# Kernel optimization log

Measured on AMD Instinct MI355X. Metric: run time of the kernel, lower is better.

## Reference

```python
import jax, jax.numpy as jnp
from jax import lax
import numpy as np

D_MODEL = 1024
BATCH = 4
SEQ = 4096
DEPTH = 2
DEC_BATCH = 32
DEC_SEQ = 64
PAST_LEN = 1024

CHUNK = 64
N_META = 16
MIX_W = D_MODEL
CONV_W = MIX_W // 4
CONV_K = 3
MLA_HEADS = 8
QK_NOPE = 64
QK_ROPE = 32
V_DIM = 64
MLA_W = MLA_HEADS * V_DIM
Q_LORA = 256
KV_LORA = 128
RWKV_HEAD = 64
RWKV_W = MIX_W - CONV_W - MLA_W
RWKV_HEADS = RWKV_W // RWKV_HEAD
DECAY_LORA = 64
ICLR_LORA = 64
SHIFT_W = 3 * RWKV_W + DECAY_LORA + ICLR_LORA
IN_SPLITS = (CONV_W, CONV_W, CONV_W, CONV_W, Q_LORA, KV_LORA, QK_ROPE, MLA_W, SHIFT_W, RWKV_W)
IN_TOTAL = sum(IN_SPLITS)
IN_OFFSETS = tuple(np.cumsum(IN_SPLITS)[:-1].tolist())
RWKV_OFFSETS = (RWKV_W, 2 * RWKV_W, 3 * RWKV_W, 3 * RWKV_W + DECAY_LORA)
ROPE_BASE = 10000.0
RMS_EPS = 1e-6
GN_EPS = 64e-5
QBLOCK = 128
NEG = -1e30
FAR_CHUNK = 2 ** 30


def rmsnorm(x, g):
    xf = x.astype(jnp.float32)
    y = xf * lax.rsqrt(jnp.mean(xf * xf, axis=-1, keepdims=True) + RMS_EPS)
    return (y * g.astype(jnp.float32)).astype(x.dtype)


def rope(x, pos):
    half = x.shape[-1] // 2
    inv = ROPE_BASE ** (-jnp.arange(half, dtype=jnp.float32) * 2.0 / x.shape[-1])
    ang = pos.astype(jnp.float32)[:, None] * inv[None, :]
    cos = jnp.cos(ang)[None, :, None, :]
    sin = jnp.sin(ang)[None, :, None, :]
    xf = x.astype(jnp.float32)
    x1, x2 = xf[..., :half], xf[..., half:]
    return jnp.concatenate([x1 * cos - x2 * sin, x1 * sin + x2 * cos], axis=-1).astype(x.dtype)


def chunk_attention(q_nope, q_rope, k_nope, k_rope, v, q_chunk, k_chunk):
    scale = (QK_NOPE + QK_ROPE) ** -0.5

    def block(args):
        qn, qr, qc = args
        s = (jnp.einsum('bqhd,bkhd->bhqk', qn, k_nope).astype(jnp.float32)
             + jnp.einsum('bqhr,bkr->bhqk', qr, k_rope).astype(jnp.float32)) * scale
        vis = k_chunk[None, :] <= qc[:, None]
        s = jnp.where(vis[None, None], s, NEG)
        p = jax.nn.softmax(s, axis=-1).astype(v.dtype)
        return jnp.einsum('bhqk,bkhd->bqhd', p, v)

    b, sq = q_nope.shape[:2]
    if sq <= QBLOCK:
        return block((q_nope, q_rope, q_chunk))
    nb = -(-sq // QBLOCK)
    pad = nb * QBLOCK - sq

    def blocks(t):
        t = jnp.pad(t, ((0, 0), (0, pad), (0, 0), (0, 0)))
        return jnp.moveaxis(t.reshape(b, nb, QBLOCK, *t.shape[2:]), 1, 0)

    qc = jnp.pad(q_chunk, (0, pad), constant_values=FAR_CHUNK).reshape(nb, QBLOCK)
    out = lax.map(block, (blocks(q_nope), blocks(q_rope), qc))
    out = jnp.moveaxis(out, 0, 1).reshape(b, nb * QBLOCK, *out.shape[3:])
    return out[:, :sq]


def rwkv7_scan(r, w, k, v, kk, a, s0):
    def step(s, inp):
        r_t, w_t, k_t, v_t, kk_t, a_t = inp
        sa = jnp.einsum('bhvk,bhk->bhv', s, -kk_t)
        s = (s * w_t[:, :, None, :] + sa[..., None] * (kk_t * a_t)[:, :, None, :]
             + v_t[..., None] * k_t[:, :, None, :])
        return s, jnp.einsum('bhvk,bhk->bhv', s, r_t)

    xs = tuple(jnp.moveaxis(t, 1, 0) for t in (r, w, k, v, kk, a))
    s, ys = lax.scan(step, s0, xs)
    return jnp.moveaxis(ys, 0, 1), s


def hybrid_layer(x, pos, q_chunk, past_chunk, ckv_past, krope_past, conv_st, shift_st, wkv_st,
                 norm_g, w_in, conv_w, q_norm_g, w_uq, kv_norm_g, w_ukv, shift_mu,
                 decay_w0, decay_w2, iclr_a0, iclr_a2, key_kk, key_ka, bonus_rk,
                 lnx_w, lnx_b, w_out):
    b, t = x.shape[:2]
    h = rmsnorm(x, norm_g)
    z = h @ w_in
    xin, bg, cg, ga, cq, ckv, kr, gb, zc, gc = jnp.split(z, IN_OFFSETS, axis=-1)

    u = cg * xin
    u_ext = jnp.concatenate([conv_st.astype(u.dtype), u], axis=1)
    conv = sum(conv_w[j] * u_ext[:, j:j + t] for j in range(CONV_K))
    y_a = bg * conv * jax.nn.silu(ga)
    new_conv = u_ext[:, -(CONV_K - 1):]

    q = (rmsnorm(cq, q_norm_g) @ w_uq).reshape(b, t, MLA_HEADS, QK_NOPE + QK_ROPE)
    q_nope = q[..., :QK_NOPE]
    q_rope = rope(q[..., QK_NOPE:], pos)
    ckv_n = rmsnorm(ckv, kv_norm_g)
    kr_r = rope(kr[:, :, None, :], pos)[:, :, 0]
    ckv_all = jnp.concatenate([ckv_past.astype(ckv_n.dtype), ckv_n], axis=1)
    kr_all = jnp.concatenate([krope_past.astype(kr_r.dtype), kr_r], axis=1)
    sk = ckv_all.shape[1]
    kv = (ckv_all @ w_ukv).reshape(b, sk, MLA_HEADS, QK_NOPE + V_DIM)
    k_chunk = jnp.concatenate([past_chunk, q_chunk])
    o = chunk_attention(q_nope, q_rope, kv[..., :QK_NOPE], kr_all, kv[..., QK_NOPE:],
                        q_chunk, k_chunk)
    y_b = o.reshape(b, t, MLA_W) * jax.nn.silu(gb)

    prev = jnp.concatenate([shift_st[:, None].astype(zc.dtype), zc[:, :-1]], axis=1)
    zs = zc + (prev - zc) * shift_mu
    r, k, v, wl, al = jnp.split(zs, RWKV_OFFSETS, axis=-1)
    w_log = -jax.nn.softplus(-(decay_w0 + jnp.tanh(wl) @ decay_w2).astype(jnp.float32)) - 0.5
    decay = jnp.exp(-jnp.exp(w_log))
    a = jax.nn.sigmoid((iclr_a0 + al @ iclr_a2).astype(jnp.float32))
    heads = lambda m: m.astype(jnp.float32).reshape(b, t, RWKV_HEADS, RWKV_HEAD)
    per_head = lambda p: p.astype(jnp.float32).reshape(RWKV_HEADS, RWKV_HEAD)
    r, k, v, decay, a = heads(r), heads(k), heads(v), heads(decay), heads(a)
    kk = k * per_head(key_kk)
    kk = kk / jnp.maximum(jnp.sqrt(jnp.sum(kk * kk, axis=-1, keepdims=True)), 1e-12)
    k = k * (1.0 + (a - 1.0) * per_head(key_ka))
    ys, s_new = rwkv7_scan(r, decay, k, v, kk, a, wkv_st.astype(jnp.float32))
    mu = jnp.mean(ys, axis=-1, keepdims=True)
    var = jnp.mean(jnp.square(ys - mu), axis=-1, keepdims=True)
    yn = (ys - mu) * lax.rsqrt(var + GN_EPS) * per_head(lnx_w) + per_head(lnx_b)
    yn = yn + jnp.sum(r * k * per_head(bonus_rk), axis=-1, keepdims=True) * v
    y_c = yn.reshape(b, t, RWKV_W).astype(x.dtype) * jax.nn.silu(gc)
    new_shift = zc[:, -1]

    y = jnp.concatenate([y_a, y_b, y_c], axis=-1) @ w_out
    return x + y, ckv_n, kr_r, new_conv, new_shift, s_new.astype(wkv_st.dtype)


def setup_inputs(seed: int = 0) -> dict:
    key = jax.random.key(seed)
    ks = jax.random.split(key, 32)
    f32 = jnp.float32
    nrm = lambda kk, shape, s: jax.random.normal(kk, shape, f32) * s
    return {
        'x_prompt': nrm(ks[0], (BATCH, SEQ, D_MODEL), 1.0),
        'x_sample': nrm(ks[1], (DEC_BATCH, DEC_SEQ, D_MODEL), 1.0),
        'cache_ckv': nrm(ks[2], (DEPTH, DEC_BATCH, PAST_LEN, KV_LORA), 1.0),
        'cache_krope': nrm(ks[3], (DEPTH, DEC_BATCH, PAST_LEN, QK_ROPE), 1.0),
        'state_conv': nrm(ks[4], (DEPTH, DEC_BATCH, CONV_K - 1, CONV_W), 1.0),
        'state_shift': nrm(ks[5], (DEPTH, DEC_BATCH, SHIFT_W), 1.0),
        'state_wkv': nrm(ks[6], (DEPTH, DEC_BATCH, RWKV_HEADS, RWKV_HEAD, RWKV_HEAD), 0.5),
        'meta_tokens': nrm(ks[7], (N_META, D_MODEL), 1.0),
        'norm_g': 1.0 + nrm(ks[8], (DEPTH, D_MODEL), 0.02),
        'w_in': nrm(ks[9], (DEPTH, D_MODEL, IN_TOTAL), D_MODEL ** -0.5),
        'conv_w': nrm(ks[10], (DEPTH, CONV_K, CONV_W), CONV_K ** -0.5),
        'q_norm_g': 1.0 + nrm(ks[11], (DEPTH, Q_LORA), 0.02),
        'w_uq': nrm(ks[12], (DEPTH, Q_LORA, MLA_HEADS * (QK_NOPE + QK_ROPE)), Q_LORA ** -0.5),
        'kv_norm_g': 1.0 + nrm(ks[13], (DEPTH, KV_LORA), 0.02),
        'w_ukv': nrm(ks[14], (DEPTH, KV_LORA, MLA_HEADS * (QK_NOPE + V_DIM)), KV_LORA ** -0.5),
        'shift_mu': jax.random.uniform(ks[15], (DEPTH, SHIFT_W), f32),
        'decay_w0': -1.0 + nrm(ks[16], (DEPTH, RWKV_W), 0.5),
        'decay_w2': nrm(ks[17], (DEPTH, DECAY_LORA, RWKV_W), 0.1 * DECAY_LORA ** -0.5),
        'iclr_a0': nrm(ks[18], (DEPTH, RWKV_W), 0.1),
        'iclr_a2': nrm(ks[19], (DEPTH, ICLR_LORA, RWKV_W), 0.1 * ICLR_LORA ** -0.5),
        'key_kk': 0.85 + nrm(ks[20], (DEPTH, RWKV_W), 0.05),
        'key_ka': 1.0 + nrm(ks[21], (DEPTH, RWKV_W), 0.05),
        'bonus_rk': nrm(ks[22], (DEPTH, RWKV_W), 0.1),
        'lnx_w': 1.0 + nrm(ks[23], (DEPTH, RWKV_W), 0.02),
        'lnx_b': nrm(ks[24], (DEPTH, RWKV_W), 0.02),
        'w_out': nrm(ks[25], (DEPTH, MIX_W, D_MODEL), (2.0 * DEPTH * MIX_W) ** -0.5),
        'final_g': 1.0 + nrm(ks[26], (D_MODEL,), 0.02),
    }


def stack_states(outs):
    return tuple(jnp.stack([o[i] for o in outs]) for i in range(5))


def reference(x_prompt, x_sample, cache_ckv, cache_krope, state_conv, state_shift, state_wkv,
              meta_tokens, norm_g, w_in, conv_w, q_norm_g, w_uq, kv_norm_g, w_ukv, shift_mu,
              decay_w0, decay_w2, iclr_a0, iclr_a2, key_kk, key_ka, bonus_rk, lnx_w, lnx_b,
              w_out, final_g):
    dt = x_prompt.dtype
    bp = x_prompt.shape[0]
    meta = jnp.broadcast_to(meta_tokens.astype(dt)[None], (bp, N_META, D_MODEL))
    hp = jnp.concatenate([meta, x_prompt], axis=1)
    tp = hp.shape[1]
    pos_p = jnp.arange(tp, dtype=jnp.int32)
    chunk_p = jnp.where(pos_p < N_META, -1, (pos_p - N_META) // CHUNK).astype(jnp.int32)
    past_chunk_p = jnp.zeros((0,), jnp.int32)
    ckv0 = jnp.zeros((bp, 0, KV_LORA), dt)
    kr0 = jnp.zeros((bp, 0, QK_ROPE), dt)
    conv0 = jnp.zeros((bp, CONV_K - 1, CONV_W), dt)
    shift0 = jnp.zeros((bp, SHIFT_W), dt)
    wkv0 = jnp.zeros((bp, RWKV_HEADS, RWKV_HEAD, RWKV_HEAD), dt)

    hs = x_sample
    ts = x_sample.shape[1]
    past = cache_ckv.shape[2]
    pos_s = past + jnp.arange(ts, dtype=jnp.int32)
    chunk_s = jnp.full((ts,), past // CHUNK, jnp.int32)
    past_chunk_s = jnp.arange(past, dtype=jnp.int32) // CHUNK

    outs_p, outs_s = [], []
    for l in range(DEPTH):
        lw = tuple(p[l] for p in (norm_g, w_in, conv_w, q_norm_g, w_uq, kv_norm_g, w_ukv,
                                   shift_mu, decay_w0, decay_w2, iclr_a0, iclr_a2, key_kk,
                                   key_ka, bonus_rk, lnx_w, lnx_b, w_out))
        hp, *st_p = hybrid_layer(hp, pos_p, chunk_p, past_chunk_p, ckv0, kr0, conv0, shift0,
                                 wkv0, *lw)
        hs, *st_s = hybrid_layer(hs, pos_s, chunk_s, past_chunk_s, cache_ckv[l], cache_krope[l],
                                 state_conv[l], state_shift[l], state_wkv[l], *lw)
        outs_p.append(st_p)
        outs_s.append(st_s)

    y_prompt = rmsnorm(hp[:, N_META:], final_g)
    y_sample = rmsnorm(hs, final_g)
    ckv_p, kr_p, conv_p, shift_p, wkv_p = stack_states(outs_p)
    ckv_s, kr_s, conv_s, shift_s, wkv_s = stack_states(outs_s)
    return (y_prompt, y_sample, ckv_p, kr_p, conv_p, shift_p, wkv_p,
            ckv_s, kr_s, conv_s, shift_s, wkv_s)
```

## Files before the change

kernel.hip:

```cpp
#include <hip/hip_runtime.h>
#include <cstdio>
#include <cstdint>
#include <type_traits>

typedef unsigned short bf16_t;
typedef short bf16x8 __attribute__((ext_vector_type(8)));
typedef float f32x4 __attribute__((ext_vector_type(4)));
typedef float f32x16 __attribute__((ext_vector_type(16)));
#define DEV __device__ __forceinline__
#define LAUNDER(x) asm volatile("" : "+v"(x))

constexpr int D = 1024;
constexpr int PT = 4112;
constexpr int NPR = 4 * PT;
constexpr int NSM = 32 * 64;
constexpr int NT = NPR + NSM;
constexpr int NTP = 18560;
constexpr int ZL = 1792;
constexpr int ZE = 1312;
constexpr int ZE_CQ = 0, ZE_CKV = 256, ZE_KR = 384, ZE_ZC = 416;
constexpr int ZL_XIN = 0, ZL_BG = 256, ZL_CG = 512, ZL_GA = 768, ZL_GB = 1024, ZL_GC = 1536;
constexpr int INP = 3200;
constexpr int KVR = 16512;
constexpr int NRW_P = 4 * 65 * 4;
constexpr int NRW = NRW_P + 32 * 4;
constexpr int RW_BYTES = 49152;
constexpr float RMS_EPS = 1e-6f;
constexpr float GN_EPS = 64e-5f;
constexpr int LDS_BYTES = 79872;

struct Prm {
  const float *x_prompt, *x_sample, *cache_ckv, *cache_krope, *state_conv, *state_shift, *state_wkv, *meta, *norm_g, *w_in,
      *conv_w, *q_norm_g, *w_uq, *kv_norm_g, *w_ukv, *shift_mu, *decay_w0, *decay_w2, *iclr_a0, *iclr_a2, *key_kk, *key_ka,
      *bonus_rk, *lnx_w, *lnx_b, *w_out, *final_g;
  float *y_prompt, *y_sample, *ckv_p, *kr_p, *conv_p, *shift_p, *wkv_p, *ckv_s, *kr_s, *conv_s, *shift_s, *wkv_s;
  unsigned* ctl;
  bf16_t *Wb_in, *Wb_uq, *Wb_ukv, *Wb_out, *dw2T, *ia2T;
  float *ropec, *ropes, *ssq_x, *ssq_q, *ssq_kv, *rkb, *xmeta;
  bf16_t *zE, *zL, *xb, *Kn, *Vt, *Kr;
  char* rw;
};

DEV float bf2f(bf16_t b) { return __uint_as_float((unsigned)b << 16); }
DEV float bflo(unsigned u) { return __uint_as_float(u << 16); }
DEV float bfhi(unsigned u) { return __uint_as_float(u & 0xffff0000u); }
typedef __bf16 hbf16x2_t __attribute__((ext_vector_type(2)));
typedef float hf32x2_t __attribute__((ext_vector_type(2)));
DEV unsigned pk2(float a, float b) { hf32x2_t f = {a, b}; hbf16x2_t r = __builtin_convertvector(f, hbf16x2_t); return __builtin_bit_cast(unsigned, r); }
DEV bf16_t f2bf(float f) { return (bf16_t)(pk2(f, 0.f) & 0xffffu); }
DEV uint2 pk4(float a, float b, float c, float d) { uint2 r; r.x = pk2(a, b); r.y = pk2(c, d); return r; }
DEV float sigmoid_(float x) { return 1.f / (1.f + __expf(-x)); }
DEV float silu_(float x) { return x / (1.f + __expf(-x)); }
DEV float wave_sum(float v) {
#pragma unroll
  for (int o = 1; o < 64; o <<= 1) v += __shfl_xor(v, o);
  return v;
}
DEV f32x16 mfma32(bf16x8 a, bf16x8 b, f32x16 c) { return __builtin_amdgcn_mfma_f32_32x32x16_bf16(a, b, c, 0, 0, 0); }
DEV f32x4 mfma16(bf16x8 a, bf16x8 b, f32x4 c) { return __builtin_amdgcn_mfma_f32_16x16x32_bf16(a, b, c, 0, 0, 0); }
DEV bf16x8 mk8(unsigned a, unsigned b, unsigned c, unsigned d) { uint4 u; u.x = a; u.y = b; u.z = c; u.w = d; return __builtin_bit_cast(bf16x8, u); }
DEV bf16x8 mk8(uint4 u) { return __builtin_bit_cast(bf16x8, u); }
DEV f32x16 zero16() { f32x16 z; for (int i = 0; i < 16; ++i) z[i] = 0.f; return z; }

DEV float* xrow_ptr(const Prm& p, int R) {
  if (R < NPR) { int s = R / PT, q = R - s * PT; return q < 16 ? p.xmeta + (size_t)(s * 16 + q) * D : p.y_prompt + ((size_t)s * 4096 + (q - 16)) * D; }
  return p.y_sample + (size_t)(R - NPR) * D;
}
DEV const float* xin_ptr(const Prm& p, int R) {
  if (R < NPR) { int s = R / PT, q = R - s * PT; return q < 16 ? p.meta + (size_t)q * D : p.x_prompt + ((size_t)s * 4096 + (q - 16)) * D; }
  return p.x_sample + (size_t)(R - NPR) * D;
}
// ... 274 lines not shown
      for (int g = 0; g < 2; ++g) {
        const int col = nb + 32 * g + 8 * fq;
        const uint4 xi = *(const uint4*)(xr + col);
        float v[8] = {bflo(xi.x), bfhi(xi.x), bflo(xi.y), bfhi(xi.y), bflo(xi.z), bfhi(xi.z), bflo(xi.w), bfhi(xi.w)};
#pragma unroll
        for (int j = 0; j < 4; ++j) { v[j] += acc[mi][2 * g][j]; v[4 + j] += acc[mi][2 * g + 1][j]; }
#pragma unroll
        for (int j = 0; j < 8; ++j) ss += v[j] * v[j];
        if (ok) { uint4 o; o.x = pk2(v[0], v[1]); o.y = pk2(v[2], v[3]); o.z = pk2(v[4], v[5]); o.w = pk2(v[6], v[7]); *(uint4*)(xr + col) = o; }
      }
      ss += __shfl_xor(ss, 16); ss += __shfl_xor(ss, 32);
      if (fq == 0 && ok) atomicAdd(p.ssq_x + (L + 1) * NTP + m, ss);
    }
  }
};

DEV void kv_prep_row(const Prm& p, int L, int R, int half, bool valid, bf16_t* At_row  ) {
  const int Rl = valid ? R : 0;
  const bf16_t* zr = p.zE + (size_t)Rl * ZE;
  const float rstd = rsqrtf(p.ssq_kv[L * NTP + Rl] * (1.f / 128.f) + RMS_EPS);
  float* outc; float* outk;
  if (Rl < NPR) { const int s = Rl / PT, q = Rl - s * PT; outc = p.ckv_p + (((size_t)L * 4 + s) * PT + q) * 128; outk = p.kr_p + (((size_t)L * 4 + s) * PT + q) * 32; }
  else { const int j = Rl - NPR; outc = p.ckv_s + ((size_t)L * NSM + j) * 128; outk = p.kr_s + ((size_t)L * NSM + j) * 32; }
  const float* g = p.kv_norm_g + L * 128 + 64 * half;
#pragma unroll
  for (int c8 = 0; c8 < 8; ++c8) {
    const uint4 u = *(const uint4*)(zr + ZE_CKV + 64 * half + 8 * c8);
    const float4 g0 = *(const float4*)(g + 8 * c8), g1 = *(const float4*)(g + 8 * c8 + 4);
    float4 y0, y1;
    y0.x = bflo(u.x) * rstd * g0.x; y0.y = bfhi(u.x) * rstd * g0.y; y0.z = bflo(u.y) * rstd * g0.z; y0.w = bfhi(u.y) * rstd * g0.w;
    y1.x = bflo(u.z) * rstd * g1.x; y1.y = bfhi(u.z) * rstd * g1.y; y1.z = bflo(u.w) * rstd * g1.z; y1.w = bfhi(u.w) * rstd * g1.w;
    if (valid) { *(float4*)(outc + 64 * half + 8 * c8) = y0; *(float4*)(outc + 64 * half + 8 * c8 + 4) = y1; }
    if (At_row) { uint4 o; o.x = pk2(y0.x, y0.y); o.y = pk2(y0.z, y0.w); o.z = pk2(y1.x, y1.y); o.w = pk2(y1.z, y1.w); *(uint4*)(At_row + 64 * half + 8 * c8) = o; }
    if (c8 & 1) __builtin_amdgcn_sched_barrier(0);
  }
  if (half == 0) {
    const int pos = pos_of(Rl);
#pragma unroll
    for (int c8 = 0; c8 < 2; ++c8) {
      const uint4 u = *(const uint4*)(zr + ZE_KR + 8 * c8), v = *(const uint4*)(zr + ZE_KR + 16 + 8 * c8);
      const float x1[8] = {bflo(u.x), bfhi(u.x), bflo(u.y), bfhi(u.y), bflo(u.z), bfhi(u.z), bflo(u.w), bfhi(u.w)};
      const float x2[8] = {bflo(v.x), bfhi(v.x), bflo(v.y), bfhi(v.y), bflo(v.z), bfhi(v.z), bflo(v.w), bfhi(v.w)};
      float y1[8], y2[8];
#pragma unroll
      for (int e = 0; e < 8; ++e) {
        const float cs = p.ropec[pos * 16 + 8 * c8 + e], sn = p.ropes[pos * 16 + 8 * c8 + e];
        y1[e] = x1[e] * cs - x2[e] * sn; y2[e] = x1[e] * sn + x2[e] * cs;
      }
      if (valid) {
        float4 o;
        o.x = y1[0]; o.y = y1[1]; o.z = y1[2]; o.w = y1[3]; *(float4*)(outk + 8 * c8) = o;
        o.x = y1[4]; o.y = y1[5]; o.z = y1[6]; o.w = y1[7]; *(float4*)(outk + 8 * c8 + 4) = o;
        o.x = y2[0]; o.y = y2[1]; o.z = y2[2]; o.w = y2[3]; *(float4*)(outk + 16 + 8 * c8) = o;
        o.x = y2[4]; o.y = y2[5]; o.z = y2[6]; o.w = y2[7]; *(float4*)(outk + 16 + 8 * c8 + 4) = o;
        if (Rl < NPR) {
          uint4 q; q.x = pk2(y1[0], y1[1]); q.y = pk2(y1[2], y1[3]); q.z = pk2(y1[4], y1[5]); q.w = pk2(y1[6], y1[7]); *(uint4*)(p.Kr + (size_t)Rl * 32 + 8 * c8) = q;
          q.x = pk2(y2[0], y2[1]); q.y = pk2(y2[2], y2[3]); q.z = pk2(y2[4], y2[5]); q.w = pk2(y2[6], y2[7]); *(uint4*)(p.Kr + (size_t)Rl * 32 + 16 + 8 * c8) = q;
        }
      }
    }
  }
}
DEV void kvproj_item(const Prm& p, int L, int mt, char* lds) {
  int tid = threadIdx.x; LAUNDER(tid);
  const int lane = tid & 63, w = __builtin_amdgcn_readfirstlane(tid >> 6), wr = w >> 1, wc = w & 1, l31 = lane & 31, hh = lane >> 5;
  bf16_t* At = (bf16_t*)lds;
  bf16_t* Bs = At + 128 * 136;
  {
    const int r = tid >> 1, half = tid & 1, R = mt * 128 + r;
    kv_prep_row(p, L, R, half, R < NPR, At + r * 136);
  }
  for (int h = 0; h < 8; ++h) {
    __syncthreads();
    {
      const bf16_t* wsrc = p.Wb_ukv + ((size_t)L * 1024 + h * 128) * 128;
#pragma unroll
      for (int i = 0; i < 8; ++i) { const int id = tid + 256 * i, row = id >> 4, cc = id & 15; *(uint4*)(Bs + row * 136 + cc * 8) = *(const uint4*)(wsrc + row * 128 + cc * 8); }
    }
    __syncthreads();
    f32x16 acc[2][2];
#pragma unroll
    for (int i = 0; i < 2; ++i)
#pragma unroll
      for (int j = 0; j < 2; ++j) acc[i][j] = zero16();
    const bf16_t* as = At + (wr * 64 + l31) * 136 + hh * 8;
    const bf16_t* bs = Bs + (wc * 64 + l31) * 136 + hh * 8;
    if (wc == 0) {
#pragma unroll 2
      for (int ks = 0; ks < 8; ++ks) {
        const bf16x8 a0 = *(const bf16x8*)(as + ks * 16), a1 = *(const bf16x8*)(as + 32 * 136 + ks * 16);
// ... 16 lines not shown
        const bf16x8 a0 = *(const bf16x8*)(as + ks * 16), a1 = *(const bf16x8*)(as + 32 * 136 + ks * 16);
        const bf16x8 b0 = *(const bf16x8*)(bs + ks * 16), b1 = *(const bf16x8*)(bs + 32 * 136 + ks * 16);
        acc[0][0] = mfma32(a0, b0, acc[0][0]); acc[0][1] = mfma32(a0, b1, acc[0][1]);
        acc[1][0] = mfma32(a1, b0, acc[1][0]); acc[1][1] = mfma32(a1, b1, acc[1][1]);
      }
#pragma unroll
      for (int j = 0; j < 2; ++j) {
        const int d = 32 * j + l31;
#pragma unroll
        for (int i = 0; i < 2; ++i)
#pragma unroll
          for (int G = 0; G < 4; ++G) {
            const int KRr = mt * 128 + wr * 64 + 32 * i + 16 * (G >> 1) + 8 * hh + 4 * (G & 1);
            *(uint2*)(p.Vt + ((size_t)h * 64 + d) * KVR + KRr) = pk4(acc[i][j][4 * G], acc[i][j][4 * G + 1], acc[i][j][4 * G + 2], acc[i][j][4 * G + 3]);
          }
      }
    }
  }
  __syncthreads();
}
DEV void sample_prep_item(const Prm& p, int L, int it) {
  int tid = threadIdx.x; LAUNDER(tid);
  const int R = NPR + it * 128 + (tid >> 1);
  kv_prep_row(p, L, R, tid & 1, true, nullptr);
}
DEV void shift_item(const Prm& p, int L, int st) {
  int tid0 = threadIdx.x; LAUNDER(tid0);
  if (tid0 < 224) {
    const int R = st < 4 ? st * PT + (PT - 1) : NPR + (st - 4) * 64 + 63;
    const uint2 u = *(const uint2*)(p.zE + (size_t)R * ZE + ZE_ZC + 4 * tid0);
    float4 v; v.x = bflo(u.x); v.y = bfhi(u.x); v.z = bflo(u.y); v.w = bfhi(u.y);
    float* dst = st < 4 ? p.shift_p + ((size_t)L * 4 + st) * 896 : p.shift_s + ((size_t)L * 32 + (st - 4)) * 896;
    *(float4*)(dst + 4 * tid0) = v;
  }
}

template <bool SAMPLE>
DEV int attn_body(const Prm& p, int L, int sb, int head, int qt, char* lds, unsigned* nctr = nullptr) {
  int tid = threadIdx.x; LAUNDER(tid);
  const int lane = tid & 63, w = __builtin_amdgcn_readfirstlane(tid >> 6), l31 = lane & 31, hh = lane >> 5;
  bf16_t* Ks = (bf16_t*)lds;
  bf16_t* Vs = Ks + (SAMPLE ? 1 : 2) * 64 * 104;
  bf16_t* Cs = Vs + (SAMPLE ? 1 : 2) * 64 * 72;
  bf16_t* Wl = Cs + 64 * 136;
  const bf16_t* Qb = (const bf16_t*)p.y_prompt;
  bf16_t* mix = p.zE;
  int Rq0, ntiles, lastvis; bool wact, rowvalid;
  if (SAMPLE) { Rq0 = NPR + 64 * sb; ntiles = 17; lastvis = 16; wact = w < 2; rowvalid = wact; }
  else if (qt >= 0) { Rq0 = sb * PT + 16 + 128 * qt; ntiles = 2 * qt + 3; lastvis = 1 + 2 * qt + (w >> 1); wact = true; rowvalid = true; }
  else { Rq0 = sb * PT; ntiles = 1; lastvis = 0; wact = (w == 0); rowvalid = wact && l31 < 16; }
  const int myrow = Rq0 + 32 * w + l31;
  const int Rld = rowvalid ? myrow : Rq0;
  bf16x8 qf[6];
  {
    const bf16_t* qp = Qb + (size_t)Rld * 768 + head * 96 + hh * 8;
#pragma unroll
    for (int ks = 0; ks < 6; ++ks) qf[ks] = *(const bf16x8*)(qp + 16 * ks);
  }
  float m_run = -1e30f, l_run = 0.f;
  f32x16 o0 = zero16(), o1 = zero16();

  uint4 a_kn0, a_kn1, a_kr, a_vt0, a_vt1;
  a_kn0 = a_kn1 = a_kr = a_vt0 = a_vt1 = make_uint4(0, 0, 0, 0);
#define PLOADX(S, TI) { const int KR0 = sb * PT + ((TI) == 0 ? 0 : 16 + 64 * ((TI) - 1)); \
    S##_kn0 = *(const uint4*)(p.Kn + ((size_t)(KR0 + (tid >> 3)) * 8 + head) * 64 + (tid & 7) * 8); \
    S##_kn1 = *(const uint4*)(p.Kn + ((size_t)(KR0 + 32 + (tid >> 3)) * 8 + head) * 64 + (tid & 7) * 8); \
// ... 157 lines not shown
      if (ti + 1 < ntiles) asm volatile("s_waitcnt vmcnt(5)" ::: "memory"); else asm volatile("s_waitcnt vmcnt(0)" ::: "memory");
      RAW_BARRIER()
      if (ti + 2 < ntiles) PDMA(ti + 2, stg2)
      const char* sp = lds + stg * 20480;
      if (ti == 0) { if (wact) compute_t(std::true_type{}, sp); }
      else if (ti == 1) { compute_t(std::false_type{}, sp); freeze(); }
      else if (ti <= lastvis) compute_f(sp);
      stg = stg == 2 ? 0 : stg + 1; stg2 = stg2 == 2 ? 0 : stg2 + 1;
    }
    __syncthreads();
#undef PDMA
#undef GLDS16
  }
  int tk = 0x7fffffff; if (nctr && tid == 0) tk = (int)atomicAdd(nctr, 1u);
  const float lt = l_run + __shfl_xor(l_run, 32);
  if (rowvalid) {
    const float inv = 1.f / lt;
    const bf16_t* gbp = p.zL + (size_t)myrow * ZL + ZL_GB + 64 * head;
    bf16_t* op = mix + (size_t)myrow * D + 256 + 64 * head;
#pragma unroll
    for (int G = 0; G < 4; ++G) {
      const int d = 8 * G + 4 * hh;
      const uint2 g0 = *(const uint2*)(gbp + d), g1 = *(const uint2*)(gbp + 32 + d);
      *(uint2*)(op + d) = pk4(o0[4 * G] * inv * silu_(bflo(g0.x)), o0[4 * G + 1] * inv * silu_(bfhi(g0.x)), o0[4 * G + 2] * inv * silu_(bflo(g0.y)), o0[4 * G + 3] * inv * silu_(bfhi(g0.y)));
      *(uint2*)(op + 32 + d) = pk4(o1[4 * G] * inv * silu_(bflo(g1.x)), o1[4 * G + 1] * inv * silu_(bfhi(g1.x)), o1[4 * G + 2] * inv * silu_(bflo(g1.y)), o1[4 * G + 3] * inv * silu_(bfhi(g1.y)));
    }
  }
  return tk;
}
DEV void attn_item(const Prm& p, int L, int id, char* lds) {
  if (id < 1024) { const int qt = 31 - (id >> 5), sh = id & 31; attn_body<false>(p, L, sh >> 3, sh & 7, qt, lds); }
  else if (id < 1280) { const int j = id - 1024; attn_body<true>(p, L, j >> 3, j & 7, 0, lds); }
  else { const int j = id - 1280; attn_body<false>(p, L, j >> 3, j & 7, -1, lds); }
}

DEV void conv_item(const Prm& p, int L, int item) {
  int tid = threadIdx.x; LAUNDER(tid);
  bf16_t* mix = p.zE;
  const int c0 = (tid & 31) * 8;
  float w0[8], w1[8], w2[8];
#pragma unroll
  for (int e = 0; e < 8; ++e) { w0[e] = p.conv_w[(L * 3 + 0) * 256 + c0 + e]; w1[e] = p.conv_w[(L * 3 + 1) * 256 + c0 + e]; w2[e] = p.conv_w[(L * 3 + 2) * 256 + c0 + e]; }
  for (int it = 0; it < 4; ++it) {
    const int R = item * 32 + it * 8 + (tid >> 5);
    if (R >= NT) continue;
    int q, T; const float* st; float* so;
    if (R < NPR) { const int s = R / PT; q = R - s * PT; T = PT; st = nullptr; so = p.conv_p + ((size_t)L * 4 + s) * 512; }
    else { const int b = (R - NPR) >> 6; q = (R - NPR) & 63; T = 64; st = p.state_conv + ((size_t)L * 32 + b) * 512; so = p.conv_s + ((size_t)L * 32 + b) * 512; }
    float u[3][8];
#pragma unroll
    for (int dlt = 0; dlt < 3; ++dlt) {
      const int t = q - 2 + dlt;
      if (t >= 0) {
        const bf16_t* zr = p.zL + (size_t)(R - 2 + dlt) * ZL;
        const uint4 xi = *(const uint4*)(zr + ZL_XIN + c0), cg = *(const uint4*)(zr + ZL_CG + c0);
        u[dlt][0] = bflo(xi.x) * bflo(cg.x); u[dlt][1] = bfhi(xi.x) * bfhi(cg.x); u[dlt][2] = bflo(xi.y) * bflo(cg.y); u[dlt][3] = bfhi(xi.y) * bfhi(cg.y);
        u[dlt][4] = bflo(xi.z) * bflo(cg.z); u[dlt][5] = bfhi(xi.z) * bfhi(cg.z); u[dlt][6] = bflo(xi.w) * bflo(cg.w); u[dlt][7] = bfhi(xi.w) * bfhi(cg.w);
      } else if (st) {
        const float* sr = st + (t + 2) * 256 + c0;
#pragma unroll
        for (int e = 0; e < 8; ++e) u[dlt][e] = sr[e];
      } else {
#pragma unroll
        for (int e = 0; e < 8; ++e) u[dlt][e] = 0.f;
      }
    }
// ... 712 lines not shown
DEV void shift_rows_item(const Prm& p, int L, int b) {
  int tid0 = threadIdx.x; LAUNDER(tid0);
  if (tid0 < 224) {
    float4 v = make_float4(0.f, 0.f, 0.f, 0.f);
    if (b < 32) v = *(const float4*)(p.state_shift + ((size_t)L * 32 + b) * 896 + 4 * tid0);
    *(uint2*)(p.zE + (size_t)(NT + b) * ZE + ZE_ZC + 4 * tid0) = pk4(v.x, v.y, v.z, v.w);
  }
}
constexpr int N_ATT = 1312;
DEV void run_p1(const Prm& p, int L, char* lds) {
  const EpiIn epi{p, L};
  const int home = (int)(xb_xcc_id() & 7u);
  int k = 0;
  constexpr int N = 145 * 24, C = (N + 7) / 8;
  int t = take_ticket(xq_ctr(p.ctl, 0, L, k, home));
  for (;;) {
    const int i = xq_resolve(p.ctl, 0, L, C, N, k, home, t, lds);
    if (i < 0) break;
    int mt, nt;
    if (i < 18 * 192) { const int b = i / 192, r = i - b * 192; nt = r >> 3; mt = 8 * b + (r & 7); } else { nt = i - 18 * 192; mt = 144; }
    t = gemm_tile(p.xb, D, p.Wb_in + (size_t)L * INP * 1024, 1024, 1024, mt * 128, nt * 128, lds, epi, xq_ctr(p.ctl, 0, L, k, home));
  }
  unsigned* ctr = p.ctl + QCTR(3, L);
  t = take_ticket(ctr);
  for (;;) {
    const int mt = q_publish(t, lds);
    if (mt >= 145 + 33) break;
    if (mt >= 145) { t = take_ticket(ctr); shift_rows_item(p, L, mt - 145); continue; }
    t = gemm_tile<EpiIn, 2>(p.xb, D, p.Wb_in + (size_t)L * INP * 1024, 1024, 1024, mt * 128, 24 * 128, lds, epi, ctr);
  }
}
DEV void run_p2(const Prm& p, int L, char* lds) {
  const EpiQ epq{p, L};
  constexpr int N1 = NRW, N2 = N1 + 129, N3 = N2 + 145 * 6, N4 = N3 + 16, N5 = N4 + 36;
  const int N6 = L == 0 ? N5 + NWT : N5;
  unsigned* ctr = p.ctl + QCTR(0, L);
  for (;;) {
    const int id = next_item(ctr, lds);
    if (id >= N6) break;
    if (id >= N5) { conv_weights_item(p, 1, id - N5, lds); continue; }
    if (id < N1) r1_item(p, L, id, lds);
    else if (id < N2) kvproj_item(p, L, id - N1, lds);
    else if (id < N3) { const int t = id - N2, mt = t / 6, nt = t - mt * 6; gemm_tile(p.zE + ZE_CQ, ZE, p.Wb_uq + (size_t)L * 768 * 256, 256, 256, mt * 128, nt * 128, lds, epq); }
    else if (id < N4) sample_prep_item(p, L, id - N3);
    else shift_item(p, L, id - N4);
  }
}
DEV void run_p3(const Prm& p, int L, char* lds) {
  int tid_ = threadIdx.x; LAUNDER(tid_);
  const int lane = tid_ & 63, w = __builtin_amdgcn_readfirstlane(tid_ >> 6);
  {
    int ndone = 0;
    for (int wi = blockIdx.x * 4 + w; wi < 576; wi += gridDim.x * 4) { r2_wave(p, L, wi, lane); ++ndone; }
    if (blockIdx.x * 4 < 576) {
      asm volatile("s_waitcnt vmcnt(0)" ::: "memory");
      __syncthreads();
      if (threadIdx.x == 0) {
        int tot = 0;
        for (int wi = blockIdx.x * 4; wi < 576; wi += gridDim.x * 4) tot += (576 - wi) < 4 ? (576 - wi) : 4;
        __builtin_amdgcn_fence(__ATOMIC_RELEASE, "agent");
        asm volatile("s_waitcnt vmcnt(0)" ::: "memory");
        __hip_atomic_fetch_add(p.ctl + R2DONE(L), (unsigned)tot, __ATOMIC_RELAXED, __HIP_MEMORY_SCOPE_AGENT);
      }
    }
    (void)ndone;
  }
  unsigned* ctr = p.ctl + QCTR(1, L);
  for (;;) {
    const int q = next_item(ctr, lds);
    if (q >= 256) break;
    attn_item(p, L, 1024 + q, lds);
  }
  {
    const int home = (int)(xb_xcc_id() & 7u);
    int k = 0;
    int tx = take_ticket(xq_ctr(p.ctl, 2, L, k, home));
    for (;;) {
      const int i = xq_resolve(p.ctl, 2, L, 128, 1024, k, home, tx, lds);
      if (i < 0) break;
      const int x = i >> 7, j = i & 127, qt = 31 - (j >> 2), pair = 4 * x + (j & 3);
      tx = attn_body<false>(p, L, pair >> 3, pair & 7, qt, lds, xq_ctr(p.ctl, 2, L, k, home));
    }
  }
  unsigned* ctr2 = p.ctl + QCTR(2, L);
  constexpr int NC = (NT + 31) / 32, NQ2 = 32 + NC + NRW / 4;
  bool r2_seen = false;
  for (;;) {
    const int q = next_item(ctr2, lds);
    if (q >= NQ2) break;
    if (q < 32) attn_item(p, L, 1280 + q, lds);
    else if (q < 32 + NC) conv_item(p, L, q - 32);
    else {
      if (!r2_seen) {
        if (threadIdx.x == 0) {
          unsigned sp = 0;
          while (__hip_atomic_load(p.ctl + R2DONE(L), __ATOMIC_RELAXED, __HIP_MEMORY_SCOPE_AGENT) < 576u) {
            __builtin_amdgcn_s_sleep(2);
            if (++sp > (1u << 22)) { atomicAdd(&p.ctl[XB_TMO], 1u); break; }
          }
          __builtin_amdgcn_fence(__ATOMIC_ACQUIRE, "agent");
          asm volatile("s_waitcnt vmcnt(0)" ::: "memory");
        }
        __syncthreads();
        r2_seen = true;
// ... 52 lines not shown
  p.y_sample = o; o += (size_t)32 * 64 * 1024;
  p.ckv_p = o; o += (size_t)2 * 4 * PT * 128;
  p.kr_p = o; o += (size_t)2 * 4 * PT * 32;
  p.conv_p = o; o += 2 * 4 * 2 * 256;
  p.shift_p = o; o += 2 * 4 * 896;
  p.wkv_p = o; o += 2 * 4 * 4 * 64 * 64;
  p.ckv_s = o; o += (size_t)2 * 32 * 64 * 128;
  p.kr_s = o; o += 2 * 32 * 64 * 32;
  p.conv_s = o; o += 2 * 32 * 2 * 256;
  p.shift_s = o; o += 2 * 32 * 896;
  p.wkv_s = o; o += 2 * 32 * 4 * 64 * 64;
  char* w = (char*)d_ws; size_t off = 0;
  auto take = [&](size_t bytes) { char* r = w + off; off = al256(off + bytes); return r; };
  p.ctl = (unsigned*)take(65536);
  p.Wb_in = (bf16_t*)take((size_t)2 * INP * 1024 * 2);
  p.Wb_uq = (bf16_t*)take((size_t)2 * 768 * 256 * 2);
  p.Wb_ukv = (bf16_t*)take((size_t)2 * 1024 * 128 * 2);
  p.Wb_out = (bf16_t*)take((size_t)2 * 1024 * 1024 * 2);
  p.dw2T = (bf16_t*)take((size_t)2 * 256 * 64 * 2);
  p.ia2T = (bf16_t*)take((size_t)2 * 256 * 64 * 2);
  p.ropec = (float*)take((size_t)PT * 16 * 4);
  p.ropes = (float*)take((size_t)PT * 16 * 4);
  p.ssq_x = (float*)take((size_t)7 * NTP * 4);
  p.ssq_q = p.ssq_x + 3 * NTP; p.ssq_kv = p.ssq_x + 5 * NTP;
  p.rkb = (float*)take((size_t)NTP * 4 * 4);
  p.xmeta = (float*)take((size_t)64 * 1024 * 4);
  p.zE = (bf16_t*)take((size_t)NTP * ZE * 2);
  p.zL = (bf16_t*)take((size_t)NTP * ZL * 2);
  p.xb = (bf16_t*)take((size_t)(NTP + 128) * D * 2);
  p.Kn = (bf16_t*)take((size_t)KVR * 512 * 2);
  p.Vt = (bf16_t*)take((size_t)512 * KVR * 2);
  p.Kr = (bf16_t*)take((size_t)KVR * 32 * 2);
  p.rw = take((size_t)NRW * RW_BYTES);
  static int grid = 0;
  if (grid == 0) {
    if (off > ws_size) { fprintf(stderr, "kernel_launch: workspace too small: need %zu have %zu\n", off, ws_size); grid = -1; return; }
    int dev = 0, cus = 0, per_cu = 0;
    (void)hipGetDevice(&dev);
    (void)hipDeviceGetAttribute(&cus, hipDeviceAttributeMultiprocessorCount, dev);
    (void)hipFuncSetAttribute((const void*)mega, hipFuncAttributeMaxDynamicSharedMemorySize, LDS_BYTES);
    (void)hipOccupancyMaxActiveBlocksPerMultiprocessor(&per_cu, (const void*)mega, 256, LDS_BYTES);
    if (per_cu > 2) per_cu = 2;
    if (per_cu < 1) { fprintf(stderr, "kernel_launch: occupancy query returned %d\n", per_cu); per_cu = 1; }
    grid = cus * per_cu;
  }
  if (grid < 0) return;
  (void)hipMemsetAsync(p.ctl, 0, 8192 * 4, stream);
  void* args[] = {&p};
  hipError_t e = hipLaunchCooperativeKernel((const void*)mega, dim3(grid), dim3(256), args, LDS_BYTES, stream);
  if (e != hipSuccess) fprintf(stderr, "cooperative launch failed: %s (grid %d)\n", hipGetErrorString(e), grid);
}
```

Baseline: 1.164 ms.

## Use absorbed-latent MLA attention for sample streams with bf16 latent key cache

```diff
diff --git a/kernel.hip b/kernel.hip
--- a/kernel.hip
+++ b/kernel.hip
@@ -28,6 +28,7 @@
 constexpr float RMS_EPS = 1e-6f;
 constexpr float GN_EPS = 64e-5f;
 constexpr int LDS_BYTES = 79872;
+constexpr int SKEYS = 1088;
 
 struct Prm {
   const float *x_prompt, *x_sample, *cache_ckv, *cache_krope, *state_conv, *state_shift, *state_wkv, *meta, *norm_g, *w_in,
@@ -37,6 +38,7 @@
   unsigned* ctl;
   bf16_t *Wb_in, *Wb_uq, *Wb_ukv, *Wb_out, *dw2T, *ia2T;
   float *ropec, *ropes, *ssq_x, *ssq_q, *ssq_kv, *rkb, *xmeta;
+  bf16_t *KL, *VLT;
   bf16_t *zE, *zL, *xb, *Kn, *Vt, *Kr;
   char* rw;
 };
@@ -377,6 +379,11 @@
     y1.x = bflo(u.z) * rstd * g1.x; y1.y = bfhi(u.z) * rstd * g1.y; y1.z = bflo(u.w) * rstd * g1.z; y1.w = bfhi(u.w) * rstd * g1.w;
     if (valid) { *(float4*)(outc + 64 * half + 8 * c8) = y0; *(float4*)(outc + 64 * half + 8 * c8 + 4) = y1; }
     if (At_row) { uint4 o; o.x = pk2(y0.x, y0.y); o.y = pk2(y0.z, y0.w); o.z = pk2(y1.x, y1.y); o.w = pk2(y1.z, y1.w); *(uint4*)(At_row + 64 * half + 8 * c8) = o; }
+    if (valid && Rl >= NPR) {
+      const int j = Rl - NPR, b = j >> 6, r = j & 63;
+      bf16_t* kl = p.KL + ((size_t)b * SKEYS + 1024 + r) * 160 + 16 * (4 * half + (c8 >> 1)) + 4 * (c8 & 1);
+      *(uint2*)kl = pk4(y0.x, y0.y, y0.z, y0.w); *(uint2*)(kl + 8) = pk4(y1.x, y1.y, y1.z, y1.w);
+    }
     if (c8 & 1) __builtin_amdgcn_sched_barrier(0);
   }
   if (half == 0) {
@@ -398,9 +405,11 @@
         o.x = y1[4]; o.y = y1[5]; o.z = y1[6]; o.w = y1[7]; *(float4*)(outk + 8 * c8 + 4) = o;
         o.x = y2[0]; o.y = y2[1]; o.z = y2[2]; o.w = y2[3]; *(float4*)(outk + 16 + 8 * c8) = o;
         o.x = y2[4]; o.y = y2[5]; o.z = y2[6]; o.w = y2[7]; *(float4*)(outk + 16 + 8 * c8 + 4) = o;
-        if (Rl < NPR) {
-          uint4 q; q.x = pk2(y1[0], y1[1]); q.y = pk2(y1[2], y1[3]); q.z = pk2(y1[4], y1[5]); q.w = pk2(y1[6], y1[7]); *(uint4*)(p.Kr + (size_t)Rl * 32 + 8 * c8) = q;
-          q.x = pk2(y2[0], y2[1]); q.y = pk2(y2[2], y2[3]); q.z = pk2(y2[4], y2[5]); q.w = pk2(y2[6], y2[7]); *(uint4*)(p.Kr + (size_t)Rl * 32 + 16 + 8 * c8) = q;
+        {
+          const int j = Rl - NPR;
+          bf16_t* krd = Rl < NPR ? p.Kr + (size_t)Rl * 32 : p.KL + ((size_t)(j >> 6) * SKEYS + 1024 + (j & 63)) * 160 + 128;
+          uint4 q; q.x = pk2(y1[0], y1[1]); q.y = pk2(y1[2], y1[3]); q.z = pk2(y1[4], y1[5]); q.w = pk2(y1[6], y1[7]); *(uint4*)(krd + 8 * c8) = q;
+          q.x = pk2(y2[0], y2[1]); q.y = pk2(y2[2], y2[3]); q.z = pk2(y2[4], y2[5]); q.w = pk2(y2[6], y2[7]); *(uint4*)(krd + 16 + 8 * c8) = q;
         }
       }
     }
@@ -483,6 +492,27 @@
     float4 v; v.x = bflo(u.x); v.y = bfhi(u.x); v.z = bflo(u.y); v.w = bfhi(u.y);
     float* dst = st < 4 ? p.shift_p + ((size_t)L * 4 + st) * 896 : p.shift_s + ((size_t)L * 32 + (st - 4)) * 896;
     *(float4*)(dst + 4 * tid0) = v;
+  }
+}
+
+DEV void lat_item(const Prm& p, int L, int j) {
+  int tid = threadIdx.x; LAUNDER(tid);
+  const int b = j >> 4, t = j & 15;
+  const float* csrc = p.cache_ckv + (((size_t)L * 32 + b) * 1024 + 64 * t) * 128;
+  const float* ksrc = p.cache_krope + (((size_t)L * 32 + b) * 1024 + 64 * t) * 32;
+  {
+    const int row = tid >> 2, qd = tid & 3;
+    const float* s = csrc + row * 128 + 32 * qd;
+    bf16_t* d = p.KL + ((size_t)b * SKEYS + 64 * t + row) * 160;
+    const float4 v0 = *(const float4*)(s), v1 = *(const float4*)(s + 4), v2 = *(const float4*)(s + 8), v3 = *(const float4*)(s + 12);
+    const float4 v4 = *(const float4*)(s + 16), v5 = *(const float4*)(s + 20), v6 = *(const float4*)(s + 24), v7 = *(const float4*)(s + 28);
+    const float4 k0 = *(const float4*)(ksrc + row * 32 + 8 * qd), k1 = *(const float4*)(ksrc + row * 32 + 8 * qd + 4);
+    uint4 a;
+    a.x = pk2(v0.x, v0.y); a.y = pk2(v0.z, v0.w); a.z = pk2(v2.x, v2.y); a.w = pk2(v2.z, v2.w); *(uint4*)(d + 32 * qd) = a;
+    a.x = pk2(v1.x, v1.y); a.y = pk2(v1.z, v1.w); a.z = pk2(v3.x, v3.y); a.w = pk2(v3.z, v3.w); *(uint4*)(d + 32 * qd + 8) = a;
+    a.x = pk2(v4.x, v4.y); a.y = pk2(v4.z, v4.w); a.z = pk2(v6.x, v6.y); a.w = pk2(v6.z, v6.w); *(uint4*)(d + 32 * qd + 16) = a;
+    a.x = pk2(v5.x, v5.y); a.y = pk2(v5.z, v5.w); a.z = pk2(v7.x, v7.y); a.w = pk2(v7.z, v7.w); *(uint4*)(d + 32 * qd + 24) = a;
+    a.x = pk2(k0.x, k0.y); a.y = pk2(k0.z, k0.w); a.z = pk2(k1.x, k1.y); a.w = pk2(k1.z, k1.w); *(uint4*)(d + 128 + 8 * qd) = a;
   }
 }
 
@@ -706,6 +736,132 @@
   if (id < 1024) { const int qt = 31 - (id >> 5), sh = id & 31; attn_body<false>(p, L, sh >> 3, sh & 7, qt, lds); }
   else if (id < 1280) { const int j = id - 1024; attn_body<true>(p, L, j >> 3, j & 7, 0, lds); }
   else { const int j = id - 1280; attn_body<false>(p, L, j >> 3, j & 7, -1, lds); }
+}
+
+typedef short v4i16_t __attribute__((ext_vector_type(4)));
+DEV uint2 lds_tr16(const char* pl) { const v4i16_t r = __builtin_amdgcn_ds_read_tr16_b64_v4i16((__attribute__((address_space(3))) v4i16_t*)pl); return __builtin_bit_cast(uint2, r); }
+DEV void attn_sample(const Prm& p, int L, int b, int hp, char* lds) {
+  int tid = threadIdx.x; LAUNDER(tid);
+  const int lane = tid & 63, w = __builtin_amdgcn_readfirstlane(tid >> 6), l31 = lane & 31, hh = lane >> 5;
+  const int head = 2 * hp + (w >> 1);
+  const bf16_t* Qb = (const bf16_t*)p.y_prompt;
+  bf16_t* mix = p.zE;
+  const int myrow = NPR + 64 * b + 32 * (w & 1) + l31;
+  bf16x8 qf[6];
+  {
+    const bf16_t* qp = Qb + (size_t)myrow * 768 + head * 96 + hh * 8;
+#pragma unroll
+    for (int ks = 0; ks < 6; ++ks) qf[ks] = *(const bf16x8*)(qp + 16 * ks);
+  }
+  unsigned kl_o0, kl_o1, kl_o2, kl_o3, kr_o;
+  {
+    const int l16 = lane >> 4, c16 = lane & 15;
+#define KROW(i) (4 * (4 * w + (i)) + l16)
+#define KLO(i) ((unsigned)(KROW(i) * 160 + ((c16 ^ (((KROW(i) & 3) << 2) | ((KROW(i) >> 2) & 3))) * 8)))
+    kl_o0 = KLO(0); kl_o1 = KLO(1); kl_o2 = KLO(2); kl_o3 = KLO(3);
+#undef KLO
+#undef KROW
+    const int r = 16 * w + (lane >> 2);
+    kr_o = (unsigned)(r * 160 + 128 + (((lane & 3) ^ ((r >> 2) & 3)) * 8));
+  }
+  const bf16_t* klb = p.KL + (size_t)b * SKEYS * 160;
+#define GLDS16(G, Lp) __builtin_amdgcn_global_load_lds((const unsigned*)(G), (LAS3 unsigned*)(Lp), 16, 0, 0)
+#define SDMA(TI, STG) { char* sb_ = lds + (STG) * 20480 + lane * 16; const bf16_t* kl_ = klb + (size_t)(TI) * 64 * 160; \
+    GLDS16(kl_ + kl_o0, sb_ + (4 * w) * 1024); GLDS16(kl_ + kl_o1, sb_ + (4 * w + 1) * 1024); GLDS16(kl_ + kl_o2, sb_ + (4 * w + 2) * 1024); GLDS16(kl_ + kl_o3, sb_ + (4 * w + 3) * 1024); \
+    GLDS16(kl_ + kr_o, sb_ + 16384 + w * 1024); }
+  SDMA(0, 0)
+  SDMA(1, 1)
+  bf16x8 qa0, qa1, qa2, qa3, qa4, qa5, qa6, qa7;
+  {
+    const float* wsrc = p.w_ukv + ((size_t)L * 128 + l31) * 1024 + head * 128 + 8 * hh;
+#define QABS(CT, QA, QB) { f32x16 acc = zero16(); \
+      _Pragma("unroll") for (int ks = 0; ks < 4; ++ks) { const float* s_ = wsrc + (size_t)(32 * (CT)) * 1024 + 16 * ks; const float4 a_ = *(const float4*)s_, c_ = *(const float4*)(s_ + 4); \
+        acc = mfma32(mk8(pk2(a_.x, a_.y), pk2(a_.z, a_.w), pk2(c_.x, c_.y), pk2(c_.z, c_.w)), qf[ks], acc); } \
+      QA = mk8(pk2(acc[0], acc[1]), pk2(acc[2], acc[3]), pk2(acc[4], acc[5]), pk2(acc[6], acc[7])); \
+      QB = mk8(pk2(acc[8], acc[9]), pk2(acc[10], acc[11]), pk2(acc[12], acc[13]), pk2(acc[14], acc[15])); }
+    QABS(0, qa0, qa1) QABS(1, qa2, qa3) QABS(2, qa4, qa5) QABS(3, qa6, qa7)
+#undef QABS
+  }
+  float m_run = -1e30f, l_run = 0.f;
+  f32x16 o0 = zero16(), o1 = zero16(), o2 = zero16(), o3 = zero16();
+  bf16x8 qf7 = mk8(0u, 0u, 0u, 0u);
+  const bf16x8 kone = mk8(hh == 0 ? 0x3F80u : 0u, 0u, 0u, 0u);
+  const int xk = ((l31 & 3) << 2) | ((l31 >> 2) & 3), x3 = (l31 >> 2) & 3;
+  int va0, va1;
+  {
+    const int g = l31 >> 4, q = (l31 >> 2) & 3, pp = l31 & 3;
+    const int rowb = (4 * hh + q) * 256 + 8 * (pp & 1) + (q << 6);
+    va0 = rowb + (((2 * g + (pp >> 1)) ^ hh) << 4);
+    va1 = rowb + 2048 + (((2 * g + (pp >> 1)) ^ (hh + 2)) << 4);
+  }
+  int stg = 0, stg2 = 2;
+  for (int ti = 0; ti < 17; ++ti) {
+    if (ti + 1 < 17) asm volatile("s_waitcnt vmcnt(5)" ::: "memory"); else asm volatile("s_waitcnt vmcnt(0)" ::: "memory");
+    RAW_BARRIER()
+    if (ti + 2 < 17) SDMA(ti + 2, stg2)
+    const char* sp = lds + stg * 20480;
+    f32x16 s0 = mfma32(kone, qf7, zero16()), s1 = s0;
+#define QKL(S, QA) { const bf16x8 k0 = *(const bf16x8*)(sp + l31 * 256 + (((2 * (S) + hh) ^ xk) << 4)), k1 = *(const bf16x8*)(sp + (l31 + 32) * 256 + (((2 * (S) + hh) ^ xk) << 4)); \
+      s0 = mfma32(k0, QA, s0); s1 = mfma32(k1, QA, s1); }
+    QKL(0, qa0) QKL(1, qa1) QKL(2, qa2) QKL(3, qa3) QKL(4, qa4) QKL(5, qa5) QKL(6, qa6) QKL(7, qa7)
+#undef QKL
+#pragma unroll
+    for (int kr = 0; kr < 2; ++kr) {
+      const bf16x8 k0 = *(const bf16x8*)(sp + 16384 + l31 * 64 + (((2 * kr + hh) ^ x3) << 4)), k1 = *(const bf16x8*)(sp + 16384 + (l31 + 32) * 64 + (((2 * kr + hh) ^ x3) << 4));
+      s0 = mfma32(k0, qf[4 + kr], s0); s1 = mfma32(k1, qf[4 + kr], s1);
+    }
+    float ps = 0.f;
+    if (ti == 0) {
+      float mx = s0[0];
+#pragma unroll
+      for (int r = 1; r < 16; ++r) mx = fmaxf(mx, s0[r]);
+#pragma unroll
+      for (int r = 0; r < 16; ++r) mx = fmaxf(mx, s1[r]);
+      mx = fmaxf(mx, __shfl_xor(mx, 32));
+      m_run = bflo(pk2(mx, 0.f));
+#pragma unroll
+      for (int r = 0; r < 16; ++r) { s0[r] -= m_run; s1[r] -= m_run; }
+      qf7 = mk8(hh == 0 ? (pk2(-m_run, 0.f) & 0xffffu) : 0u, 0u, 0u, 0u);
+    }
+#pragma unroll
+    for (int r = 0; r < 16; ++r) { s0[r] = __builtin_amdgcn_exp2f(s0[r]); ps += s0[r]; }
+#pragma unroll
+    for (int r = 0; r < 16; ++r) { s1[r] = __builtin_amdgcn_exp2f(s1[r]); ps += s1[r]; }
+    l_run += ps;
+    const bf16x8 pf0 = mk8(pk2(s0[0], s0[1]), pk2(s0[2], s0[3]), pk2(s0[4], s0[5]), pk2(s0[6], s0[7]));
+    const bf16x8 pf1 = mk8(pk2(s0[8], s0[9]), pk2(s0[10], s0[11]), pk2(s0[12], s0[13]), pk2(s0[14], s0[15]));
+    const bf16x8 pf2 = mk8(pk2(s1[0], s1[1]), pk2(s1[2], s1[3]), pk2(s1[4], s1[5]), pk2(s1[6], s1[7]));
+    const bf16x8 pf3 = mk8(pk2(s1[8], s1[9]), pk2(s1[10], s1[11]), pk2(s1[12], s1[13]), pk2(s1[14], s1[15]));
+#define PVT(S, CT, PF, OT) { const uint2 a_ = lds_tr16(sp + (va0 ^ ((CT) << 6)) + (S) * 4096), b_ = lds_tr16(sp + (va1 ^ ((CT) << 6)) + (S) * 4096); \
+      OT = mfma32(mk8(a_.x, a_.y, b_.x, b_.y), PF, OT); }
+#define PVL(S, PF) PVT(S, 0, PF, o0) PVT(S, 1, PF, o1) PVT(S, 2, PF, o2) PVT(S, 3, PF, o3)
+    PVL(0, pf0) PVL(1, pf1) PVL(2, pf2) PVL(3, pf3)
+#undef PVL
+#undef PVT
+    stg = stg == 2 ? 0 : stg + 1; stg2 = stg2 == 2 ? 0 : stg2 + 1;
+  }
+#undef SDMA
+#undef GLDS16
+  __syncthreads();
+  const float lt = l_run + __shfl_xor(l_run, 32);
+  const float inv = 1.f / lt;
+  f32x16 e0 = zero16(), e1 = zero16();
+  const bf16_t* wv = p.Wb_ukv + ((size_t)L * 1024 + head * 128 + 64 + l31) * 128 + 8 * hh;
+#define OEXP(S, OT, RB) { const bf16x8 ob = mk8(pk2(OT[RB] * inv, OT[RB + 1] * inv), pk2(OT[RB + 2] * inv, OT[RB + 3] * inv), pk2(OT[RB + 4] * inv, OT[RB + 5] * inv), pk2(OT[RB + 6] * inv, OT[RB + 7] * inv)); \
+    e0 = mfma32(*(const bf16x8*)(wv + 16 * (S)), ob, e0); e1 = mfma32(*(const bf16x8*)(wv + 32 * 128 + 16 * (S)), ob, e1); }
+  OEXP(0, o0, 0) OEXP(1, o0, 8) OEXP(2, o1, 0) OEXP(3, o1, 8) OEXP(4, o2, 0) OEXP(5, o2, 8) OEXP(6, o3, 0) OEXP(7, o3, 8)
+#undef OEXP
+  {
+    const bf16_t* gbp = p.zL + (size_t)myrow * ZL + ZL_GB + 64 * head;
+    bf16_t* op = mix + (size_t)myrow * D + 256 + 64 * head;
+#pragma unroll
+    for (int G = 0; G < 4; ++G) {
+      const int d = 8 * G + 4 * hh;
+      const uint2 g0 = *(const uint2*)(gbp + d), g1 = *(const uint2*)(gbp + 32 + d);
+      *(uint2*)(op + d) = pk4(e0[4 * G] * silu_(bflo(g0.x)), e0[4 * G + 1] * silu_(bfhi(g0.x)), e0[4 * G + 2] * silu_(bflo(g0.y)), e0[4 * G + 3] * silu_(bfhi(g0.y)));
+      *(uint2*)(op + 32 + d) = pk4(e1[4 * G] * silu_(bflo(g1.x)), e1[4 * G + 1] * silu_(bfhi(g1.x)), e1[4 * G + 2] * silu_(bflo(g1.y)), e1[4 * G + 3] * silu_(bfhi(g1.y)));
+    }
+  }
 }
 
 DEV void conv_item(const Prm& p, int L, int item) {
@@ -1484,7 +1640,7 @@
 }
 DEV void run_p2(const Prm& p, int L, char* lds) {
   const EpiQ epq{p, L};
-  constexpr int N1 = NRW, N2 = N1 + 129, N3 = N2 + 145 * 6, N4 = N3 + 16, N5 = N4 + 36;
+  constexpr int N1 = NRW, N2 = N1 + 129, N3 = N2 + 145 * 6, N4 = N3 + 16, N4b = N4 + 512, N5 = N4b + 36;
   const int N6 = L == 0 ? N5 + NWT : N5;
   unsigned* ctr = p.ctl + QCTR(0, L);
   for (;;) {
@@ -1495,7 +1651,8 @@
     else if (id < N2) kvproj_item(p, L, id - N1, lds);
     else if (id < N3) { const int t = id - N2, mt = t / 6, nt = t - mt * 6; gemm_tile(p.zE + ZE_CQ, ZE, p.Wb_uq + (size_t)L * 768 * 256, 256, 256, mt * 128, nt * 128, lds, epq); }
     else if (id < N4) sample_prep_item(p, L, id - N3);
-    else shift_item(p, L, id - N4);
+    else if (id < N4b) lat_item(p, L, id - N4);
+    else shift_item(p, L, id - N4b);
   }
 }
 DEV void run_p3(const Prm& p, int L, char* lds) {
@@ -1520,8 +1677,8 @@
   unsigned* ctr = p.ctl + QCTR(1, L);
   for (;;) {
     const int q = next_item(ctr, lds);
-    if (q >= 256) break;
-    attn_item(p, L, 1024 + q, lds);
+    if (q >= 128) break;
+    attn_sample(p, L, q >> 2, q & 3, lds);
   }
   {
     const int home = (int)(xb_xcc_id() & 7u);
@@ -1640,6 +1797,8 @@
   p.Vt = (bf16_t*)take((size_t)512 * KVR * 2);
   p.Kr = (bf16_t*)take((size_t)KVR * 32 * 2);
   p.rw = take((size_t)NRW * RW_BYTES);
+  p.KL = (bf16_t*)((char*)p.y_prompt + ((size_t)32 << 20));
+  p.VLT = p.KL + (size_t)32 * SKEYS * 160;
   static int grid = 0;
   if (grid == 0) {
     if (off > ws_size) { fprintf(stderr, "kernel_launch: workspace too small: need %zu have %zu\n", off, ws_size); grid = -1; return; }
```

New measurement: 1.149 ms. No clear change (-1.3%).
